# Kernel tuning notes

Hardware: AMD Instinct MI355X
Metric: run time of the kernel (lower is better)

The kernel has to match this reference:

```python
import jax
import jax.numpy as jnp
from jax import lax

D_MODEL = 1024
BATCH = 8
SEQ = 2048
DEPTH = 4
DEC_BATCH = 128
DEC_SEQ = 4

N_MEM = 256
RW_HEADS = 12
RW_HEAD = 64
D_RW = RW_HEADS * RW_HEAD
W_LORA = 64
A_LORA = 64
V_LORA = 32
G_LORA = 128
RW_COLS = 3 * D_RW + W_LORA + A_LORA + G_LORA
GN_EPS = 64e-5
LRU_BLOCKS = 12
LRU_BW = 64
D_LRU = LRU_BLOCKS * LRU_BW
CONV_W = 4
LRU_C = 8.0
XA_HEADS = 4
XA_HEAD = 128
D_XA = XA_HEADS * XA_HEAD
N_BRANCH = 3
D_IN = RW_COLS + 2 * D_LRU + D_XA + N_BRANCH * D_MODEL
IN_SPLITS = (RW_COLS, RW_COLS + D_LRU, RW_COLS + 2 * D_LRU, RW_COLS + 2 * D_LRU + D_XA)
RW_SPLITS = (D_RW, 2 * D_RW, 3 * D_RW, 3 * D_RW + W_LORA, 3 * D_RW + W_LORA + A_LORA)
D_FF = ((-(-8 * D_MODEL // 3) + 255) // 256) * 256
ALPHA = (2 * DEPTH) ** 0.25
BETA = (8 * DEPTH) ** -0.25
LN_EPS = 1e-5


f32 = jnp.float32


def _layer_norm(x, g, b, eps=LN_EPS):
    xf = x.astype(f32)
    mu = jnp.mean(xf, axis=-1, keepdims=True)
    var = jnp.mean(jnp.square(xf - mu), axis=-1, keepdims=True)
    return ((xf - mu) * lax.rsqrt(var + eps) * g.astype(f32) + b.astype(f32)).astype(x.dtype)


def _token_shift(p, prev, mu):
    p_prev = jnp.concatenate([prev[:, None].astype(p.dtype), p[:, :-1]], axis=1)
    return p + (p_prev - p) * mu


def _wkv7_scan(r, decay, k, v, kk, a, s0):
    def step(S, inp):
        r_t, w_t, k_t, v_t, kk_t, a_t = inp
        sa = jnp.einsum('bhvk,bhk->bhv', S, -kk_t)
        S = (S * w_t[:, :, None, :] + sa[..., None] * (kk_t * a_t)[:, :, None, :]
             + v_t[..., None] * k_t[:, :, None, :])
        y = jnp.einsum('bhvk,bhk->bhv', S, r_t)
        return S, y
    xs = tuple(jnp.moveaxis(t.astype(f32), 1, 0) for t in (r, decay, k, v, kk, a))
    S, ys = lax.scan(step, s0.astype(f32), xs)
    return jnp.moveaxis(ys, 0, 1), S


def _rwkv7_branch(l, p_rw, shift_prev, s0, v_first, P):
    B, T, _ = p_rw.shape
    xs = _token_shift(p_rw, shift_prev, P['rw_mu'][l])
    r, k, v, wd, ad, gd = jnp.split(xs, RW_SPLITS, axis=-1)
    w = -jax.nn.softplus(-(P['rw_w0'][l] + jnp.tanh(wd) @ P['rw_w2'][l])) - 0.5
    decay = jnp.exp(-jnp.exp(w.astype(f32)))
    a = jax.nn.sigmoid(P['rw_a0'][l] + ad @ P['rw_a2'][l])
    g = jax.nn.sigmoid(gd) @ P['rw_g2'][l]
    if l == 0:
        v_first = v
    else:
        j = l - 1
        v = v + (v_first - v) * jax.nn.sigmoid(P['rw_v0'][j] + (v @ P['rw_v1'][j]) @ P['rw_v2'][j])
    heads = lambda t: t.reshape(B, T, RW_HEADS, RW_HEAD)
    kk = heads(k * P['rw_kk'][l]).astype(f32)
    kk = kk / jnp.maximum(jnp.sqrt(jnp.sum(kk * kk, axis=-1, keepdims=True)), 1e-12)
    k = k * (1 + (a - 1) * P['rw_ka'][l])
    rh, kh, vh = heads(r), heads(k), heads(v)
    y, s_new = _wkv7_scan(rh, heads(decay), kh, vh, kk, heads(a), s0)
    y = _layer_norm(y.astype(p_rw.dtype), P['rw_gn_g'][l].reshape(RW_HEADS, RW_HEAD),
                    P['rw_gn_b'][l].reshape(RW_HEADS, RW_HEAD), GN_EPS)
    bonus = jnp.sum(rh * kh * P['rw_rk'][l], axis=-1, keepdims=True) * vh
    out = ((y + bonus).reshape(B, T, D_RW) * g) @ P['w_rw_out'][l]
    return out, v_first, s_new.astype(p_rw.dtype)


def _lin_combine(c1, c2):
    a1, u1 = c1
    a2, u2 = c2
    return a1 * a2, a2 * u1 + u2


def _rglru_branch(l, p_lx, p_lg, conv_buf, h0, P):
    B, T, _ = p_lx.shape
    xpad = jnp.concatenate([conv_buf.astype(p_lx.dtype), p_lx], axis=1)
    w = P['lru_conv_w'][l]
    xc = P['lru_conv_b'][l] + w[CONV_W - 1] * p_lx
    for j in range(CONV_W - 1):
        xc = xc + w[j] * xpad[:, j:j + T]
    xh = xc.reshape(B, T, LRU_BLOCKS, LRU_BW)
    rg = jax.nn.sigmoid(jnp.einsum('btni,nij->btnj', xh, P['lru_w_rg'][l])
                        + P['lru_b_rg'][l].reshape(LRU_BLOCKS, LRU_BW))
    ig = jax.nn.sigmoid(jnp.einsum('btni,nij->btnj', xh, P['lru_w_ig'][l])
                        + P['lru_b_ig'][l].reshape(LRU_BLOCKS, LRU_BW))
    log_a = -LRU_C * rg.astype(f32) * jax.nn.softplus(
        -P['lru_lambda'][l].astype(f32)).reshape(LRU_BLOCKS, LRU_BW)
    a = jnp.exp(log_a).reshape(B, T, D_LRU)
    u = (jnp.sqrt(-jnp.expm1(2.0 * log_a)) * (ig * xh).astype(f32)).reshape(B, T, D_LRU)
    a_cum, u_cum = lax.associative_scan(_lin_combine, (a, u), axis=1)
    h = a_cum * h0.astype(f32)[:, None] + u_cum
    out = (h.astype(p_lg.dtype) * jax.nn.gelu(p_lg)) @ P['w_lru_out'][l]
    return out, xpad[:, T:], h[:, -1].astype(p_lx.dtype)


def _memory_branch(l, q, mem_k, mem_v, P):
    B, T, _ = q.shape
    qh = q.reshape(B, T, XA_HEADS, XA_HEAD)
    s = jnp.einsum('bthd,bmhd->bhtm', qh, mem_k.astype(q.dtype)).astype(f32) * (XA_HEAD ** -0.5)
    p = jax.nn.softmax(s, axis=-1).astype(q.dtype)
    o = jnp.einsum('bhtm,bmhd->bthd', p, mem_v.astype(q.dtype)).reshape(B, T, D_XA)
    return o @ P['w_xa_out'][l]


def _layer(l, x, mem_k, mem_v, shift_prev, s0, conv_buf, h0, v_first, P):
    proj = x @ P['w_in'][l]
    p_rw, p_lx, p_lg, q, gates = jnp.split(proj, IN_SPLITS, axis=-1)
    o_rw, v_first, s_new = _rwkv7_branch(l, p_rw, shift_prev, s0, v_first, P)
    o_lru, conv_new, h_new = _rglru_branch(l, p_lx, p_lg, conv_buf, h0, P)
    o_xa = _memory_branch(l, q, mem_k, mem_v, P)
    g_rw, g_lru, g_xa = jnp.split(jax.nn.sigmoid(gates), N_BRANCH, axis=-1)
    mix = (g_rw * o_rw + g_lru * o_lru + g_xa * o_xa) @ P['w_o'][l]
    x = _layer_norm(ALPHA * x + mix, P['ln1_g'][l], P['ln1_b'][l])
    u, gt = jnp.split(x @ P['w_ffn_in'][l], 2, axis=-1)
    ffn = (jax.nn.silu(gt) * u) @ P['w_ffn_out'][l]
    x = _layer_norm(ALPHA * x + ffn, P['ln2_g'][l], P['ln2_b'][l])
    return x, v_first, p_rw[:, -1], s_new, conv_new, h_new


def _trunk(x, mem_k, mem_v, shift, wkv, conv, h, P):
    v_first = None
    n_sh, n_wkv, n_conv, n_h = [], [], [], []
    for l in range(DEPTH):
        x, v_first, s_sh, s_wkv, s_conv, s_h = _layer(
            l, x, mem_k[l], mem_v[l], shift[l], wkv[l], conv[l], h[l], v_first, P)
        n_sh.append(s_sh)
        n_wkv.append(s_wkv)
        n_conv.append(s_conv)
        n_h.append(s_h)
    return x, jnp.stack(n_sh), jnp.stack(n_wkv), jnp.stack(n_conv), jnp.stack(n_h)


def _nrm(k, shape, scale):
    return jax.random.normal(k, shape, f32) * scale


def setup_inputs(seed: int = 0) -> dict:
    key = jax.random.key(seed)
    ks = iter(jax.random.split(key, 48))
    nk = lambda: next(ks)
    u_lam = jax.random.uniform(nk(), (DEPTH, D_LRU), f32, 0.9, 0.999)
    s_lam = u_lam ** (1.0 / LRU_C)
    d = {}
    d['x_prompt'] = _nrm(nk(), (BATCH, SEQ, D_MODEL), 1.0)
    d['x_sample'] = _nrm(nk(), (DEC_BATCH, DEC_SEQ, D_MODEL), 1.0)
    d['mem_prompt'] = _nrm(nk(), (BATCH, N_MEM, D_MODEL), 1.0)
    d['state_rwkv_shift'] = _nrm(nk(), (DEPTH, DEC_BATCH, RW_COLS), 1.0)
    d['state_rwkv_wkv'] = _nrm(nk(), (DEPTH, DEC_BATCH, RW_HEADS, RW_HEAD, RW_HEAD), 0.3)
    d['state_lru_conv'] = _nrm(nk(), (DEPTH, DEC_BATCH, CONV_W - 1, D_LRU), 1.0)
    d['state_lru_h'] = _nrm(nk(), (DEPTH, DEC_BATCH, D_LRU), 0.5)
    d['cache_mem_k'] = _nrm(nk(), (DEPTH, DEC_BATCH, N_MEM, XA_HEADS, XA_HEAD), 1.0)
    d['cache_mem_v'] = _nrm(nk(), (DEPTH, DEC_BATCH, N_MEM, XA_HEADS, XA_HEAD), 1.0)
    d['w_in'] = _nrm(nk(), (DEPTH, D_MODEL, D_IN), D_MODEL ** -0.5)
    d['rw_mu'] = jax.random.uniform(nk(), (DEPTH, RW_COLS), f32, 0.0, 1.0)
    d['rw_w0'] = jax.random.uniform(nk(), (DEPTH, D_RW), f32, -4.0, 1.0)
    d['rw_w2'] = _nrm(nk(), (DEPTH, W_LORA, D_RW), 0.5 * W_LORA ** -0.5)
    d['rw_a0'] = _nrm(nk(), (DEPTH, D_RW), 0.5)
    d['rw_a2'] = _nrm(nk(), (DEPTH, A_LORA, D_RW), A_LORA ** -0.5)
    d['rw_g2'] = _nrm(nk(), (DEPTH, G_LORA, D_RW), G_LORA ** -0.5)
    d['rw_v0'] = _nrm(nk(), (DEPTH - 1, D_RW), 0.5)
    d['rw_v1'] = _nrm(nk(), (DEPTH - 1, D_RW, V_LORA), D_RW ** -0.5)
    d['rw_v2'] = _nrm(nk(), (DEPTH - 1, V_LORA, D_RW), V_LORA ** -0.5)
    d['rw_kk'] = 0.85 + _nrm(nk(), (DEPTH, D_RW), 0.05)
    d['rw_ka'] = 1.0 + _nrm(nk(), (DEPTH, D_RW), 0.05)
    d['rw_rk'] = _nrm(nk(), (DEPTH, RW_HEADS, RW_HEAD), 0.1)
    d['rw_gn_g'] = 1.0 + _nrm(nk(), (DEPTH, D_RW), 0.02)
    d['rw_gn_b'] = _nrm(nk(), (DEPTH, D_RW), 0.02)
    d['w_rw_out'] = _nrm(nk(), (DEPTH, D_RW, D_MODEL), D_RW ** -0.5)
    d['lru_conv_w'] = _nrm(nk(), (DEPTH, CONV_W, D_LRU), CONV_W ** -0.5)
    d['lru_conv_b'] = _nrm(nk(), (DEPTH, D_LRU), 0.02)
    d['lru_w_rg'] = _nrm(nk(), (DEPTH, LRU_BLOCKS, LRU_BW, LRU_BW), LRU_BW ** -0.5)
    d['lru_b_rg'] = _nrm(nk(), (DEPTH, D_LRU), 0.1)
    d['lru_w_ig'] = _nrm(nk(), (DEPTH, LRU_BLOCKS, LRU_BW, LRU_BW), LRU_BW ** -0.5)
    d['lru_b_ig'] = _nrm(nk(), (DEPTH, D_LRU), 0.1)
    d['lru_lambda'] = jnp.log(s_lam) - jnp.log1p(-s_lam)
    d['w_lru_out'] = _nrm(nk(), (DEPTH, D_LRU, D_MODEL), D_LRU ** -0.5)
    d['w_mem_kv'] = _nrm(nk(), (DEPTH, D_MODEL, 2 * D_XA), D_MODEL ** -0.5)
    d['w_xa_out'] = _nrm(nk(), (DEPTH, D_XA, D_MODEL), D_XA ** -0.5)
    d['w_o'] = _nrm(nk(), (DEPTH, D_MODEL, D_MODEL), BETA * D_MODEL ** -0.5)
    d['ln1_g'] = 1.0 + _nrm(nk(), (DEPTH, D_MODEL), 0.02)
    d['ln1_b'] = _nrm(nk(), (DEPTH, D_MODEL), 0.02)
    d['w_ffn_in'] = _nrm(nk(), (DEPTH, D_MODEL, 2 * D_FF), D_MODEL ** -0.5)
    d['w_ffn_out'] = _nrm(nk(), (DEPTH, D_FF, D_MODEL), BETA * D_FF ** -0.5)
# ... rest of the reference not shown
```

## Files before the change

### kernel.hip

```cpp
#include <hip/hip_runtime.h>
#include <hip/hip_cooperative_groups.h>
#include <cstdio>
namespace cg = cooperative_groups;

typedef unsigned short bf16_t;
typedef __attribute__((ext_vector_type(8))) short bf16x8;
typedef __attribute__((ext_vector_type(4))) float f32x4;

constexpr int D = 1024, MP = 16384, MS = 512, MT = 16896, NL = 4;
constexpr int DIN = 7680, DRW = 768, DLRU = 768, DXA = 512, DFF = 2816, RWC = 2560;
constexpr int C_LX = 2560, C_LG = 3328, C_Q = 4096, C_G = 4608;
constexpr int NSEQ = 136;
constexpr float ALPHA = 1.681792830507429f;

constexpr size_t O_Y = 0;
constexpr size_t O_SHP = O_Y + (size_t)MT * D;
constexpr size_t O_WKVP = O_SHP + (size_t)NL * 8 * RWC;
constexpr size_t O_CONVP = O_WKVP + (size_t)NL * 8 * 12 * 64 * 64;
constexpr size_t O_HP = O_CONVP + (size_t)NL * 8 * 3 * DLRU;
constexpr size_t O_MKP = O_HP + (size_t)NL * 8 * DLRU;
constexpr size_t O_MVP = O_MKP + (size_t)NL * 8 * 256 * 512;
constexpr size_t O_SHS = O_MVP + (size_t)NL * 8 * 256 * 512;
constexpr size_t O_WKVS = O_SHS + (size_t)NL * 128 * RWC;
constexpr size_t O_CONVS = O_WKVS + (size_t)NL * 128 * 12 * 64 * 64;
// ... 382 lines not shown
  }
  {
    uint2* mb = (uint2*)(ws + B_MEMB);
    const float4* m = (const float4*)p.in[I_MEM];
    const size_t n4 = (size_t)2048 * D / 4;
    for (size_t i = gtid; i < n4; i += gsz) {
      float4 v = m[i];
      uint2 o;
      o.x = (unsigned)f2bf(v.x) | ((unsigned)f2bf(v.y) << 16);
      o.y = (unsigned)f2bf(v.z) | ((unsigned)f2bf(v.w) << 16);
      mb[i] = o;
    }
  }
  {
    bf16_t* v1t = (bf16_t*)(ws + W_V1T);
    const float* v1 = p.in[I_V1];
    for (size_t i = gtid; i < (size_t)3 * 768 * 32; i += gsz) {
      int j = (int)(i / (768 * 32)), r = (int)(i % (768 * 32));
      int n = r / 768, k = r % 768;
      v1t[i] = f2bf(v1[(size_t)j * 768 * 32 + (size_t)k * 32 + n]);
    }
  }
  {
    bf16_t* v2t = (bf16_t*)(ws + W_V2T);
    const float* v2 = p.in[I_V2];
    for (size_t i = gtid; i < (size_t)3 * 768 * 32; i += gsz) {
      int j = (int)(i / (768 * 32)), r = (int)(i % (768 * 32));
      int n = r / 32, k = r % 32;
      v2t[i] = f2bf(v2[(size_t)j * 32 * 768 + (size_t)k * 768 + n]);
    }
  }
}

__device__ void phase_proj(const Params& p, int l, char* lds) {
  const int TX = tid_();
  char* ws = p.ws;
  const bf16_t* xb = (const bf16_t*)(ws + B_XB);
  const bf16_t* wt = (const bf16_t*)(ws + W_IN) + (size_t)l * DIN * D;
  bf16_t* proj = (bf16_t*)(ws + B_PROJ);
  const int lane = TX & 63, wv = TX >> 6, wr = wv >> 1, wc = wv & 1, fr = lane & 15, fq = lane >> 4;
  const int nN = DIN / 128, ntiles = (MT / 128) * nN;
  const int nextra = (l == 0) ? NL * 16 * 8 : 0;
  for (TileIter it = tile_iter(ntiles + nextra); it.L < it.Lend; it.L += it.step) {
    const int tile = it.L;
    f32x4 acc[4][4];
    zero_acc(acc);
    if (tile >= nextra) {
      int tm, tn;
      tile_mn(tile - nextra, MT / 128, nN, tm, tn);
      const int m0 = tm * 128, n0 = tn * 128;
      gemm_main<4, 4>(xb, D, wt, D, D, m0, n0, lds, acc);
#pragma unroll
      for (int mt = 0; mt < 4; ++mt) {
        const int row = m0 + wr * 64 + mt * 16 + fr, col = n0 + wc * 64 + fq * 16;
        uint4* dst = (uint4*)(proj + (size_t)row * DIN + col);
        dst[0] = pack8(acc[mt][0], acc[mt][1]);
        dst[1] = pack8(acc[mt][2], acc[mt][3]);
      }
    } else {
      const int e = tile;
      const int ll = e / 128, r = e % 128;
      const int m0 = (r / 8) * 128, n0 = (r % 8) * 128;
      const bf16_t* memb = (const bf16_t*)(ws + B_MEMB);
      const bf16_t* wm = (const bf16_t*)(ws + W_MEMKV) + (size_t)ll * D * D;
      gemm_main<4, 4>(memb, D, wm, D, D, m0, n0, lds, acc);
      bf16_t* kb = (bf16_t*)(ws + B_KB);
      bf16_t* vtb = (bf16_t*)(ws + B_VTB);
#pragma unroll
      for (int mt = 0; mt < 4; ++mt)
#pragma unroll
        for (int nt = 0; nt < 4; ++nt)
#pragma unroll
          for (int i = 0; i < 4; ++i) {
            int row = m0 + wr * 64 + mt * 16 + fr, col = n0 + wc * 64 + fq * 16 + nt * 4 + i;
            int b = row >> 8, key = row & 255;
            float v = acc[mt][nt][i];
            if (col < 512) {
              p.out[O_MKP + ((size_t)(ll * 8 + b) * 256 + key) * 512 + col] = v;
              kb[((size_t)(ll * 8 + b) * 256 + key) * 512 + col] = f2bf(v);
            } else {
              int c2 = col - 512, h = c2 >> 7, d = c2 & 127;
              p.out[O_MVP + ((size_t)(ll * 8 + b) * 256 + key) * 512 + c2] = v;
              vtb[(((size_t)(ll * 8 + b) * 4 + h) * 128 + d) * 256 + key] = f2bf(v);
            }
          }
    }
  }
}

__device__ __forceinline__ float prw_prev(const Params& p, const bf16_t* proj, int l, int tok, int seq, int t, int c) {
  if (t > 0) return bf2f(proj[(size_t)(tok - 1) * DIN + c]);
  if (seq >= 8) return p.in[I_SSHIFT][((size_t)l * 128 + (seq - 8)) * RWC + c];
  return 0.f;
}
__device__ __forceinline__ float plx_back(const Params& p, const bf16_t* proj, int l, int tok, int seq, int t, int j, int ch) {
  if (t - j >= 0) return bf2f(proj[(size_t)(tok - j) * DIN + C_LX + ch]);
  if (seq >= 8) return p.in[I_SCONV][(((size_t)l * 128 + (seq - 8)) * 3 + (3 + t - j)) * DLRU + ch];
  return 0.f;
}

__device__ __forceinline__ float2 ld_bf2(const bf16_t* p) {
  const unsigned u = *(const unsigned*)p;
  return make_float2(__uint_as_float(u << 16), __uint_as_float(u & 0xffff0000u));
}
__device__ __forceinline__ unsigned pk_bf2(float a, float b) { return (unsigned)f2bf(a) | ((unsigned)f2bf(b) << 16); }
__device__ __forceinline__ float2 prw_prev2(const Params& p, const bf16_t* proj, int l, int tok, int seq, int t, int c) {
  if (t > 0) return ld_bf2(proj + (size_t)(tok - 1) * DIN + c);
  if (seq >= 8) return *(const float2*)(p.in[I_SSHIFT] + ((size_t)l * 128 + (seq - 8)) * RWC + c);
  return make_float2(0.f, 0.f);
}
__device__ __forceinline__ float2 plx_back2(const Params& p, const bf16_t* proj, int l, int tok, int seq, int t, int j, int ch) {
  if (t - j >= 0) return ld_bf2(proj + (size_t)(tok - j) * DIN + C_LX + ch);
  if (seq >= 8) return *(const float2*)(p.in[I_SCONV] + (((size_t)l * 128 + (seq - 8)) * 3 + (3 + t - j)) * DLRU + ch);
  return make_float2(0.f, 0.f);
}

__device__ void phase_prep(const Params& p, int l, char* lds) {
  const int TX = tid_();
  char* ws = p.ws;
// ... 64 lines not shown
    if (l > 0) {
      __syncthreads();
      const bf16_t* v1t = (const bf16_t*)(ws + W_V1T) + (size_t)(l - 1) * 32 * DRW;
      f32x4 acc0 = f32x4{0, 0, 0, 0}, acc1 = acc0;
      const int fo = swz(fr, fq * 16);
#pragma unroll
      for (int kk = 0; kk < 6; ++kk) {
        const int ks = wv * 6 + kk;
        const bf16x8 af = *(const bf16x8*)(lds + ks * 1024 + fo);
        const bf16x8 b0 = *(const bf16x8*)(v1t + (size_t)fr * DRW + ks * 32 + fq * 8);
        const bf16x8 b1 = *(const bf16x8*)(v1t + (size_t)(16 + fr) * DRW + ks * 32 + fq * 8);
        acc0 = MFMA(af, b0, acc0);
        acc1 = MFMA(af, b1, acc1);
      }
      float* red = (float*)(lds + 24576);
#pragma unroll
      for (int i = 0; i < 4; ++i) {
        red[(wv * 16 + fq * 4 + i) * 32 + fr] = acc0[i];
        red[(wv * 16 + fq * 4 + i) * 32 + 16 + fr] = acc1[i];
      }
      __syncthreads();
      {
        const int row = tid >> 4, c2 = (tid & 15) * 2;
        float s0 = 0.f, s1 = 0.f;
#pragma unroll
        for (int w = 0; w < 4; ++w) { s0 += red[(w * 16 + row) * 32 + c2]; s1 += red[(w * 16 + row) * 32 + c2 + 1]; }
        *(unsigned*)(vmid + (size_t)(tokb + row) * 32 + c2) = pk_bf2(s0, s1);
      }
      __syncthreads();
    }
  }
}

__device__ void phase_lora(const Params& p, int l, char* lds) {
  const int TX = tid_();
  char* ws = p.ws;
  const bf16_t* proj = (const bf16_t*)(ws + B_PROJ);
  const bf16_t* L = (const bf16_t*)(ws + B_LBUF);
  const bf16_t* vmid = (const bf16_t*)(ws + B_VMID);
  const bf16_t* XC = (const bf16_t*)(ws + B_ALRU);
  const int lane = TX & 63, wv = TX >> 6, fr = lane & 15, fq = lane >> 4;
  const int NRW = (MT / 128) * 12;
  for (int item = blockIdx.x; item < 2 * NRW; item += gridDim.x) {
    if (item < NRW) {
      const int h = item % 12, tb = (item / 12) * 128 + wv * 32;
      const bf16_t* w2t = (const bf16_t*)(ws + W_W2T) + ((size_t)l * DRW + h * 64) * 64;
      const bf16_t* a2t = (const bf16_t*)(ws + W_A2T) + ((size_t)l * DRW + h * 64) * 64;
      const bf16_t* g2t = (const bf16_t*)(ws + W_G2T) + ((size_t)l * DRW + h * 64) * 128;
      bf16_t* gbuf = (bf16_t*)(ws + B_GBUF);
      {
        f32x4 ag[2][4];
#pragma unroll
        for (int a = 0; a < 2; ++a)
#pragma unroll
          for (int b = 0; b < 4; ++b) ag[a][b] = f32x4{0, 0, 0, 0};
#pragma unroll
        for (int ks = 0; ks < 4; ++ks) {
          bf16x8 af[2], bf_[4];
#pragma unroll
          for (int mt = 0; mt < 2; ++mt) af[mt] = *(const bf16x8*)(L + (size_t)(tb + mt * 16 + fr) * 256 + 128 + ks * 32 + fq * 8);
#pragma unroll
          for (int nt = 0; nt < 4; ++nt) bf_[nt] = *(const bf16x8*)(g2t + (size_t)(nt * 16 + fr) * 128 + ks * 32 + fq * 8);
#pragma unroll
          for (int mt = 0; mt < 2; ++mt)
#pragma unroll
            for (int nt = 0; nt < 4; ++nt) ag[mt][nt] = MFMA(af[mt], bf_[nt], ag[mt][nt]);
        }
#pragma unroll
        for (int mt = 0; mt < 2; ++mt)
#pragma unroll
          for (int nt = 0; nt < 4; ++nt)
#pragma unroll
            for (int i = 0; i < 4; ++i)
              gbuf[(size_t)(tb + mt * 16 + fq * 4 + i) * DRW + h * 64 + nt * 16 + fr] = f2bf(ag[mt][nt][i]);
      }
      f32x4 aw[2][4], aa[2][4], av[2][4];
#pragma unroll
// ... 74 lines not shown
            if (l > 0) {
              float vf = bf2f(vfirst[(size_t)tok * DRW + c]);
              vv[nt] = vx + (vf - vx) * sigmoidf_(v0[nt] + av[mt][nt][i]);
            } else {
              vfirst[(size_t)tok * DRW + c] = f2bf(vx);
              vv[nt] = vx;
            }
            kkr[nt] = kx[nt] * kkp[nt];
            kmod[nt] = kx[nt] * (1.f + (aval[nt] - 1.f) * kap[nt]);
            ss += kkr[nt] * kkr[nt];
            s1 += kkr[nt] * aval[nt] * rr[nt];
            s2 += kmod[nt] * rr[nt];
            s3 += rr[nt] * kmod[nt] * rkp[nt];
          }
          ss = red16_sum(ss); s1 = red16_sum(s1); s2 = red16_sum(s2); s3 = red16_sum(s3);
          const float inv = 1.f / fmaxf(sqrtf(ss), 1e-12f);
          char* so = scan + ((size_t)tok * 12 + h) * 896;
#pragma unroll
          for (int nt = 0; nt < 4; ++nt) {
            const int cc = nt * 16 + fr;
            float kkn = kkr[nt] * inv;
            ((float*)so)[cc] = dec[nt];
            ((bf16_t*)(so + 256))[cc] = f2bf(dec[nt] * rr[nt]);
            ((bf16_t*)(so + 384))[cc] = f2bf(-kkn);
            ((bf16_t*)(so + 512))[cc] = f2bf(kkn * aval[nt]);
            ((bf16_t*)(so + 640))[cc] = f2bf(kmod[nt]);
            ((bf16_t*)(so + 768))[cc] = f2bf(vv[nt]);
          }
          if (fr == 0) {
            float4 cv = make_float4(s1 * inv, s2, s3, 0.f);
            *(float4*)(cbuf + ((size_t)tok * 12 + h) * 4) = cv;
          }
        }
    } else {
      const int it = item - NRW;
      const int nb = it % 12, tb = (it / 12) * 128 + wv * 32;
      const bf16_t* rgt = (const bf16_t*)(ws + W_RGT) + ((size_t)l * 12 + nb) * 4096;
      const bf16_t* igt = (const bf16_t*)(ws + W_IGT) + ((size_t)l * 12 + nb) * 4096;
      f32x4 ar[2][4], ai[2][4];
#pragma unroll
      for (int a = 0; a < 2; ++a)
#pragma unroll
        for (int b = 0; b < 4; ++b) { ar[a][b] = f32x4{0, 0, 0, 0}; ai[a][b] = ar[a][b]; }
#pragma unroll
      for (int ks = 0; ks < 2; ++ks) {
        bf16x8 af[2], b1[4], b2[4];
#pragma unroll
        for (int mt = 0; mt < 2; ++mt) af[mt] = *(const bf16x8*)(XC + (size_t)(tb + mt * 16 + fr) * DLRU + nb * 64 + ks * 32 + fq * 8);
#pragma unroll
        for (int nt = 0; nt < 4; ++nt) {
          b1[nt] = *(const bf16x8*)(rgt + (size_t)(nt * 16 + fr) * 64 + ks * 32 + fq * 8);
          b2[nt] = *(const bf16x8*)(igt + (size_t)(nt * 16 + fr) * 64 + ks * 32 + fq * 8);
        }
#pragma unroll
        for (int mt = 0; mt < 2; ++mt)
#pragma unroll
          for (int nt = 0; nt < 4; ++nt) {
            ar[mt][nt] = MFMA(af[mt], b1[nt], ar[mt][nt]);
            ai[mt][nt] = MFMA(af[mt], b2[nt], ai[mt][nt]);
          }
      }
      float* abuf = (float*)(ws + B_ABUF);
      float* ubuf = (float*)(ws + B_UBUF);
#pragma unroll
      for (int nt = 0; nt < 4; ++nt) {
        const int c = nb * 64 + nt * 16 + fr;
        const float brg = p.in[I_BRG][(size_t)l * DLRU + c], big = p.in[I_BIG][(size_t)l * DLRU + c];
        const float sp = softplusf_(-p.in[I_LAMBDA][(size_t)l * DLRU + c]);
#pragma unroll
        for (int mt = 0; mt < 2; ++mt)
#pragma unroll
          for (int i = 0; i < 4; ++i) {
            const int tok = tb + mt * 16 + fq * 4 + i;
            float rg = sigmoidf_(ar[mt][nt][i] + brg), ig = sigmoidf_(ai[mt][nt][i] + big);
            float la = -8.f * rg * sp;
            float a = __expf(la);
            float xc = ubuf[(size_t)tok * DLRU + c];
            float u = sqrtf(fmaxf(-expm1f(2.f * la), 0.f)) * (ig * xc);
            abuf[(size_t)tok * DLRU + c] = a;
            ubuf[(size_t)tok * DLRU + c] = u;
          }
      }
    }
  }
}

constexpr int STEP_B = 1552;
struct WkvOps { float4 w4, r4, n4, b4, k4; float v; float2 cc; };
__device__ __forceinline__ void wkv_load(WkvOps& o, const char* b, int kq, int vrow) {
  o.w4 = *(const float4*)(b + kq * 16);
  o.r4 = *(const float4*)(b + 256 + kq * 16);
  o.n4 = *(const float4*)(b + 512 + kq * 16);
  o.b4 = *(const float4*)(b + 768 + kq * 16);
  o.k4 = *(const float4*)(b + 1024 + kq * 16);
  o.v = *(const float*)(b + 1280 + vrow * 4);
  o.cc = *(const float2*)(b + 1536);
}
__device__ __forceinline__ void wkv_step(const WkvOps& o, float& S0, float& S1, float& S2, float& S3, float& ykeep, bool keep) {
  float sa = S0 * o.n4.x + S1 * o.n4.y + S2 * o.n4.z + S3 * o.n4.w;
  float z = S0 * o.r4.x + S1 * o.r4.y + S2 * o.r4.z + S3 * o.r4.w;
  sa = red16_sum(sa);
  z = red16_sum(z);
  const float y = z + sa * o.cc.x + o.v * o.cc.y;
  ykeep = keep ? y : ykeep;
  S0 = S0 * o.w4.x + (sa * o.b4.x + o.v * o.k4.x);
  S1 = S1 * o.w4.y + (sa * o.b4.y + o.v * o.k4.y);
  S2 = S2 * o.w4.z + (sa * o.b4.z + o.v * o.k4.z);
  S3 = S3 * o.w4.w + (sa * o.b4.w + o.v * o.k4.w);
}

struct WkvStage { uint4 st[4]; float4 cst; };
__device__ __forceinline__ void wkv_stage_load(WkvStage& g, const char* scan, const float* cbuf, int tid, int tok0, int h, int c, int T) {
  const int ns = min(16, T - c * 16);
#pragma unroll
// ... 323 lines not shown
  constexpr int N_WKVP = 96 * 4, N_LRUP = 8 * 24, N_ATTP = 1024, N_WKVS = 128 * 12, N_LRUS = 384, N_ATTS = 512;
  constexpr int E1 = N_WKVP, E2 = E1 + N_LRUP, E3 = E2 + N_ATTP, E4 = E3 + N_WKVS, E5 = E4 + N_LRUS, E6 = E5 + N_ATTS;
  for (;;) {
    __syncthreads();
    if (TX == 0) *s_item = atomicAdd(cnt, 1);
    __syncthreads();
    const int it = *s_item;
    if (it >= E6) break;
    if (it < E1) {
      const int qt = it & 3, bh = it >> 2;
      wkv_scan_item(p, l, bh / 12, bh % 12, qt, lds);
    } else if (it < E2) {
      const int j = it - E1;
      lru_scan_prompt_item(p, l, j / 24, j % 24, lds);
    } else if (it < E3) {
      const int j = it - E2;
      attn_prompt_item(p, l, j >> 7, (j >> 5) & 3, j & 31, lds);
    } else if (it < E4) {
      const int j = it - E3;
      wkv_scan_item(p, l, 8 + j / 12, j % 12, -1, lds);
    } else if (it < E5) {
      const int j = it - E4;
      lru_scan_item(p, l, 8 + j / 3, j % 3);
    } else {
      const int j = it - E5;
      attn_sample_item(p, l, j >> 2, j & 3, lds);
    }
  }
}

__device__ void phase_post(const Params& p, int l) {
  const int TX = tid_();
  char* ws = p.ws;
  const int tid = TX, lane = tid & 63, wv = tid >> 6;
  const float* ybuf = (const float*)(ws + B_YBUF);
  const float* cbuf = (const float*)(ws + B_CBUF);
  const bf16_t* gbuf = (const bf16_t*)(ws + B_GBUF);
  const char* scan = ws + B_SCAN;
  const float* hbuf = (const float*)(ws + B_UBUF);
  const bf16_t* proj = (const bf16_t*)(ws + B_PROJ);
  bf16_t* arw = (bf16_t*)(ws + B_ARW);
  bf16_t* alru = (bf16_t*)(ws + B_ALRU);
  const float* gng = p.in[I_GNG] + (size_t)l * DRW;
  const float* gnb = p.in[I_GNB] + (size_t)l * DRW;
  for (int tok = blockIdx.x; tok < MT; tok += gridDim.x) {
#pragma unroll
    for (int hh = 0; hh < 3; ++hh) {
      const int h = wv + hh * 4, c = h * 64 + lane;
      const float y = ybuf[(size_t)tok * DRW + c];
      const float mean = wave_sum(y) * (1.f / 64.f);
      const float d = y - mean;
      const float var = wave_sum(d * d) * (1.f / 64.f);
      const float yn = d * rsqrtf(var + 64e-5f) * gng[c] + gnb[c];
      const float c3 = cbuf[((size_t)tok * 12 + h) * 4 + 2];
      const float v = bf2f(((const bf16_t*)(scan + ((size_t)tok * 12 + h) * 896 + 768))[lane]);
      const float g = bf2f(gbuf[(size_t)tok * DRW + c]);
      arw[(size_t)tok * DRW + c] = f2bf((yn + c3 * v) * g);
    }
    for (int c = tid; c < DLRU; c += 256) {
      const float hv = hbuf[(size_t)tok * DLRU + c];
      const float x = bf2f(proj[(size_t)tok * DIN + C_LG + c]);
      const float ge = 0.5f * x * (1.f + tanhf(0.7978845608028654f * (x + 0.044715f * x * x * x)));
      alru[(size_t)tok * DLRU + c] = f2bf(hv * ge);
    }
  }
}

__device__ void phase_merge(const Params& p, int l, char* lds) {
  const int TX = tid_();
  char* ws = p.ws;
  const bf16_t* proj = (const bf16_t*)(ws + B_PROJ);
  bf16_t* mixin = (bf16_t*)(ws + B_MIXIN);
  const int lane = TX & 63, wv = TX >> 6, wr = wv >> 1, wc = wv & 1, fr = lane & 15, fq = lane >> 4;
  const int ntiles = (MT / 128) * 16;
  for (TileIter it = tile_iter(ntiles); it.L < it.Lend; it.L += it.step) {
    int tm, tn;
    tile_mn(it.L, MT / 128, 16, tm, tn);
    const int m0 = tm * 128, n0 = tn * 64;
    f32x4 sum[4][2], acc[4][2];
    zero_acc(sum);
#pragma unroll 1
    for (int br = 0; br < 3; ++br) {
      zero_acc(acc);
      const bf16_t* A; const bf16_t* Bt; int K;
      if (br == 0) { A = (const bf16_t*)(ws + B_ARW); Bt = (const bf16_t*)(ws + W_RWOUT) + (size_t)l * D * DRW; K = DRW; }
      else if (br == 1) { A = (const bf16_t*)(ws + B_ALRU); Bt = (const bf16_t*)(ws + W_LRUOUT) + (size_t)l * D * DLRU; K = DLRU; }
      else { A = (const bf16_t*)(ws + B_AXA); Bt = (const bf16_t*)(ws + W_XAOUT) + (size_t)l * D * DXA; K = DXA; }
      gemm_main<4, 2>(A, K, Bt, K, K, m0, n0, lds, acc);
#pragma unroll
      for (int mt = 0; mt < 4; ++mt) {
        const int row = m0 + wr * 64 + mt * 16 + fr, col = n0 + wc * 32 + fq * 8;
        const uint4 gq = *(const uint4*)(proj + (size_t)row * DIN + C_G + br * D + col);
        const unsigned gw[4] = {gq.x, gq.y, gq.z, gq.w};
#pragma unroll
        for (int nt = 0; nt < 2; ++nt)
#pragma unroll
          for (int i = 0; i < 4; ++i) {
            const unsigned w = gw[nt * 2 + (i >> 1)];
            const float gv = __uint_as_float((i & 1) ? (w & 0xffff0000u) : (w << 16));
            sum[mt][nt][i] += sigmoidf_(gv) * acc[mt][nt][i];
          }
      }
    }
#pragma unroll
    for (int mt = 0; mt < 4; ++mt) {
      const int row = m0 + wr * 64 + mt * 16 + fr, col = n0 + wc * 32 + fq * 8;
      *(uint4*)(mixin + (size_t)row * D + col) = pack8(sum[mt][0], sum[mt][1]);
    }
  }
}

__device__ void phase_resid_gemm(const Params& p, const bf16_t* A, const bf16_t* Bt, int K, char* lds) {
  const int TX = tid_();
  char* ws = p.ws;
  const float* xf = (const float*)(ws + B_XF);
  float* t = p.out + O_Y;
  const int lane = TX & 63, wv = TX >> 6, wr = wv >> 1, wc = wv & 1, fr = lane & 15, fq = lane >> 4;
  const int ntiles = (MT / 128) * 8;
  for (TileIter it = tile_iter(ntiles); it.L < it.Lend; it.L += it.step) {
    int tm, tn;
    tile_mn(it.L, MT / 128, 8, tm, tn);
    const int m0 = tm * 128, n0 = tn * 128;
    f32x4 acc[4][4];
    zero_acc(acc);
    gemm_main<4, 4>(A, K, Bt, K, K, m0, n0, lds, acc);
#pragma unroll
    for (int mt = 0; mt < 4; ++mt) {
      const int row = m0 + wr * 64 + mt * 16 + fr, col = n0 + wc * 64 + fq * 16;
      const float4* xs = (const float4*)(xf + (size_t)row * D + col);
      float4* ts = (float4*)(t + (size_t)row * D + col);
#pragma unroll
      for (int nt = 0; nt < 4; ++nt) {
        const float4 xv = xs[nt];
        ts[nt] = make_float4(ALPHA * xv.x + acc[mt][nt][0], ALPHA * xv.y + acc[mt][nt][1], ALPHA * xv.z + acc[mt][nt][2], ALPHA * xv.w + acc[mt][nt][3]);
      }
    }
  }
}

__device__ void phase_ln(const Params& p, const float* g, const float* bta, bool final_out) {
  const int TX = tid_();
  char* ws = p.ws;
  const int lane = TX & 63, wv = TX >> 6;
  float* t = p.out + O_Y;
  float* xf = (float*)(ws + B_XF);
  bf16_t* xb = (bf16_t*)(ws + B_XB);
  for (int r4 = blockIdx.x; r4 < MT / 4; r4 += gridDim.x) {
    const int row = r4 * 4 + wv;
    float4 v[4];
    float s = 0.f;
#pragma unroll
    for (int j = 0; j < 4; ++j) {
      v[j] = *(const float4*)(t + (size_t)row * D + j * 256 + lane * 4);
      s += v[j].x + v[j].y + v[j].z + v[j].w;
    }
    const float mean = wave_sum(s) * (1.f / 1024.f);
    float q = 0.f;
#pragma unroll
    for (int j = 0; j < 4; ++j) {
      v[j].x -= mean; v[j].y -= mean; v[j].z -= mean; v[j].w -= mean;
      q += v[j].x * v[j].x + v[j].y * v[j].y + v[j].z * v[j].z + v[j].w * v[j].w;
    }
    const float rstd = rsqrtf(wave_sum(q) * (1.f / 1024.f) + 1e-5f);
#pragma unroll
    for (int j = 0; j < 4; ++j) {
      const int c = j * 256 + lane * 4;
      const float4 gg = *(const float4*)(g + c), bb = *(const float4*)(bta + c);
      float4 o;
      o.x = v[j].x * rstd * gg.x + bb.x; o.y = v[j].y * rstd * gg.y + bb.y;
      o.z = v[j].z * rstd * gg.z + bb.z; o.w = v[j].w * rstd * gg.w + bb.w;
      if (final_out) {
        *(float4*)(t + (size_t)row * D + c) = o;
      } else {
        *(float4*)(xf + (size_t)row * D + c) = o;
        uint2 ob;
        ob.x = (unsigned)f2bf(o.x) | ((unsigned)f2bf(o.y) << 16);
        ob.y = (unsigned)f2bf(o.z) | ((unsigned)f2bf(o.w) << 16);
        *(uint2*)(xb + (size_t)row * D + c) = ob;
      }
    }
  }
}

__device__ void phase_ffn_in(const Params& p, int l, char* lds) {
  const int TX = tid_();
  char* ws = p.ws;
  const bf16_t* xb = (const bf16_t*)(ws + B_XB);
  const bf16_t* wt = (const bf16_t*)(ws + W_FFNIN) + (size_t)l * 2 * DFF * D;
  bf16_t* act = (bf16_t*)(ws + B_ACT);
  const int lane = TX & 63, wv = TX >> 6, wr = wv >> 1, wc = wv & 1, fr = lane & 15, fq = lane >> 4;
  const int nN = 2 * DFF / 128, ntiles = (MT / 128) * nN;
  for (TileIter it = tile_iter(ntiles); it.L < it.Lend; it.L += it.step) {
    int tm, tn;
    tile_mn(it.L, MT / 128, nN, tm, tn);
    const int m0 = tm * 128, n0 = tn * 128;
    f32x4 acc[4][4];
    zero_acc(acc);
    gemm_main<4, 4>(xb, D, wt, D, D, m0, n0, lds, acc);
    const int jb = (n0 + wc * 64 + fq * 16) / 2;
#pragma unroll
    for (int mt = 0; mt < 4; ++mt) {
      const int row = m0 + wr * 64 + mt * 16 + fr;
      f32x4 o0, o1;
#pragma unroll
      for (int i = 0; i < 4; ++i) {
        const float g0 = acc[mt][2][i], g1 = acc[mt][3][i];
        o0[i] = g0 * sigmoidf_(g0) * acc[mt][0][i];
        o1[i] = g1 * sigmoidf_(g1) * acc[mt][1][i];
      }
      *(uint4*)(act + (size_t)row * DFF + jb) = pack8(o0, o1);
    }
  }
}

__global__ void __launch_bounds__(256, 2) fwd_megakernel(Params p) {
  cg::grid_group grid = cg::this_grid();
  __shared__ __attribute__((aligned(1024))) char lds[LDS_BYTES];
  __shared__ int s_item;
  __shared__ uint4 xb_words;
  char* ws = p.ws;
  if (threadIdx.x == 0) xb_words = make_uint4(0u, 0u, 0u, 0u);
  __syncthreads();
  XcdBarrier xb = xcd_barrier_post((unsigned*)(ws + B_BAR), (volatile LAS unsigned*)&xb_words);
  constexpr int NPH = 1 + NL * 11;
#pragma unroll 1
  for (int ph = 0; ph < NPH; ++ph) {
    int phl = ph;
    asm volatile("" : "+s"(phl));
    if (phl == 0) {
      phase_convert(p, lds);
    } else {
      const int l = (phl - 1) / 11, k = (phl - 1) % 11;
      switch (k) {
        case 0: phase_proj(p, l, lds); break;
        case 1: phase_prep(p, l, lds); break;
        case 2: phase_lora(p, l, lds); break;
        case 3: phase_mix(p, l, lds, &s_item); break;
        case 4: phase_post(p, l); break;
        case 5: phase_merge(p, l, lds); break;
        case 6: phase_resid_gemm(p, (const bf16_t*)(ws + B_MIXIN), (const bf16_t*)(ws + W_O) + (size_t)l * D * D, D, lds); break;
        case 7: phase_ln(p, p.in[I_LN1G] + (size_t)l * D, p.in[I_LN1B] + (size_t)l * D, false); break;
        case 8: phase_ffn_in(p, l, lds); break;
        case 9: phase_resid_gemm(p, (const bf16_t*)(ws + B_ACT), (const bf16_t*)(ws + W_FFNOUT) + (size_t)l * D * DFF, DFF, lds); break;
        default: phase_ln(p, p.in[I_LN2G] + (size_t)l * D, p.in[I_LN2B] + (size_t)l * D, l == NL - 1); break;
// ... 32 lines not shown
```

Measured before the change: 10.15 ms.

## Overlap next-tile GEMM prologue with epilogue and vectorize LRU/post phases

Splits the GEMM into a prologue and a loop in the projection, residual and FFN-in phases, so the next tile's initial loads are issued before the current tile's epilogue stores. This hides global-load latency between tiles. Separately, the LRU gate computation swaps the MFMA operands so each lane owns four contiguous channels, and the post phase is rewritten so bias, state and output accesses are float4/uint2 wide. The post phase also uses an exp-based tanh for GeLU. The LoRA loop is split into two loops, and the changes add register pressure and rely on gemm_prologue/gemm_loop helpers defined elsewhere.

```diff
diff --git a/kernel.hip b/kernel.hip
--- a/kernel.hip
+++ b/kernel.hip
@@ -438,24 +438,44 @@
   }
 }
 
+struct ProjTile { const bf16_t* A; const bf16_t* Bt; int m0, n0, ll; bool main; };
+__device__ __forceinline__ ProjTile proj_tile(const Params& p, int l, int tile, int nextra) {
+  char* ws = p.ws;
+  ProjTile t;
+  if (tile >= nextra) {
+    int tm, tn;
+    tile_mn(tile - nextra, MT / 128, DIN / 128, tm, tn);
+    t.A = (const bf16_t*)(ws + B_XB); t.Bt = (const bf16_t*)(ws + W_IN) + (size_t)l * DIN * D;
+    t.m0 = tm * 128; t.n0 = tn * 128; t.ll = l; t.main = true;
+  } else {
+    const int ll = tile / 128, r = tile % 128;
+    t.A = (const bf16_t*)(ws + B_MEMB); t.Bt = (const bf16_t*)(ws + W_MEMKV) + (size_t)ll * D * D;
+    t.m0 = (r / 8) * 128; t.n0 = (r % 8) * 128; t.ll = ll; t.main = false;
+  }
+  return t;
+}
+
 __device__ void phase_proj(const Params& p, int l, char* lds) {
   const int TX = tid_();
   char* ws = p.ws;
-  const bf16_t* xb = (const bf16_t*)(ws + B_XB);
-  const bf16_t* wt = (const bf16_t*)(ws + W_IN) + (size_t)l * DIN * D;
   bf16_t* proj = (bf16_t*)(ws + B_PROJ);
   const int lane = TX & 63, wv = TX >> 6, wr = wv >> 1, wc = wv & 1, fr = lane & 15, fq = lane >> 4;
-  const int nN = DIN / 128, ntiles = (MT / 128) * nN;
+  const int ntiles = (MT / 128) * (DIN / 128);
   const int nextra = (l == 0) ? NL * 16 * 8 : 0;
-  for (TileIter it = tile_iter(ntiles + nextra); it.L < it.Lend; it.L += it.step) {
-    const int tile = it.L;
+  TileIter it = tile_iter(ntiles + nextra);
+  bool have = it.L < it.Lend;
+  ProjTile cur;
+  if (have) { cur = proj_tile(p, l, it.L, nextra); gemm_prologue<4, 4>(cur.A, D, cur.Bt, D, cur.m0, cur.n0, lds); }
+  while (have) {
     f32x4 acc[4][4];
     zero_acc(acc);
-    if (tile >= nextra) {
-      int tm, tn;
-      tile_mn(tile - nextra, MT / 128, nN, tm, tn);
-      const int m0 = tm * 128, n0 = tn * 128;
-      gemm_main<4, 4>(xb, D, wt, D, D, m0, n0, lds, acc);
+    gemm_loop<4, 4>(cur.A, D, cur.Bt, D, D, cur.m0, cur.n0, lds, acc);
+    const int Ln = it.L + it.step;
+    const bool hn = Ln < it.Lend;
+    ProjTile nxt = cur;
+    if (hn) { nxt = proj_tile(p, l, Ln, nextra); gemm_prologue<4, 4>(nxt.A, D, nxt.Bt, D, nxt.m0, nxt.n0, lds); }
+    const int m0 = cur.m0, n0 = cur.n0;
+    if (cur.main) {
 #pragma unroll
       for (int mt = 0; mt < 4; ++mt) {
         const int row = m0 + wr * 64 + mt * 16 + fr, col = n0 + wc * 64 + fq * 16;
@@ -464,12 +484,7 @@
         dst[1] = pack8(acc[mt][2], acc[mt][3]);
       }
     } else {
-      const int e = tile;
-      const int ll = e / 128, r = e % 128;
-      const int m0 = (r / 8) * 128, n0 = (r % 8) * 128;
-      const bf16_t* memb = (const bf16_t*)(ws + B_MEMB);
-      const bf16_t* wm = (const bf16_t*)(ws + W_MEMKV) + (size_t)ll * D * D;
-      gemm_main<4, 4>(memb, D, wm, D, D, m0, n0, lds, acc);
+      const int ll = cur.ll;
       bf16_t* kb = (bf16_t*)(ws + B_KB);
       bf16_t* vtb = (bf16_t*)(ws + B_VTB);
 #pragma unroll
@@ -491,6 +506,7 @@
             }
           }
     }
+    it.L = Ln; have = hn; cur = nxt;
   }
 }
 
@@ -621,6 +637,20 @@
   }
 }
 
+__device__ __forceinline__ void unpack4(const uint2 q, float (&o)[4]) {
+  o[0] = __uint_as_float(q.x << 16); o[1] = __uint_as_float(q.x & 0xffff0000u);
+  o[2] = __uint_as_float(q.y << 16); o[3] = __uint_as_float(q.y & 0xffff0000u);
+}
+__device__ __forceinline__ void prw_prev4(const Params& p, const bf16_t* proj, int l, int tok, int seq, int t, int c, float (&o)[4]) {
+  if (t > 0) { unpack4(*(const uint2*)(proj + (size_t)(tok - 1) * DIN + c), o); return; }
+  if (seq >= 8) {
+    const float4 s = *(const float4*)(p.in[I_SSHIFT] + ((size_t)l * 128 + (seq - 8)) * RWC + c);
+    o[0] = s.x; o[1] = s.y; o[2] = s.z; o[3] = s.w;
+    return;
+  }
+  o[0] = 0.f; o[1] = 0.f; o[2] = 0.f; o[3] = 0.f;
+}
+
 __device__ void phase_lora(const Params& p, int l, char* lds) {
   const int TX = tid_();
   char* ws = p.ws;
@@ -628,10 +658,12 @@
   const bf16_t* L = (const bf16_t*)(ws + B_LBUF);
   const bf16_t* vmid = (const bf16_t*)(ws + B_VMID);
   const bf16_t* XC = (const bf16_t*)(ws + B_ALRU);
-  const int lane = TX & 63, wv = TX >> 6, fr = lane & 15, fq = lane >> 4;
   const int NRW = (MT / 128) * 12;
-  for (int item = blockIdx.x; item < 2 * NRW; item += gridDim.x) {
-    if (item < NRW) {
+  for (int item = blockIdx.x; item < NRW; item += gridDim.x) {
+    int txl = TX;
+    asm volatile("" : "+v"(txl));
+    const int lane = txl & 63, wv = txl >> 6, fr = lane & 15, fq = lane >> 4;
+    {
       const int h = item % 12, tb = (item / 12) * 128 + wv * 32;
       const bf16_t* w2t = (const bf16_t*)(ws + W_W2T) + ((size_t)l * DRW + h * 64) * 64;
       const bf16_t* a2t = (const bf16_t*)(ws + W_A2T) + ((size_t)l * DRW + h * 64) * 64;
@@ -772,11 +804,18 @@
             *(float4*)(cbuf + ((size_t)tok * 12 + h) * 4) = cv;
           }
         }
-    } else {
+    }
+  }
+  for (int item = NRW + (int)blockIdx.x; item < 2 * NRW; item += gridDim.x) {
+    int txl = TX;
+    asm volatile("" : "+v"(txl));
+    const int lane = txl & 63, wv = txl >> 6, fr = lane & 15, fq = lane >> 4;
+    {
       const int it = item - NRW;
       const int nb = it % 12, tb = (it / 12) * 128 + wv * 32;
       const bf16_t* rgt = (const bf16_t*)(ws + W_RGT) + ((size_t)l * 12 + nb) * 4096;
       const bf16_t* igt = (const bf16_t*)(ws + W_IGT) + ((size_t)l * 12 + nb) * 4096;
+      const int wrow0 = (fr >> 2) * 16 + (fr & 3);
       f32x4 ar[2][4], ai[2][4];
 #pragma unroll
       for (int a = 0; a < 2; ++a)
@@ -789,37 +828,42 @@
         for (int mt = 0; mt < 2; ++mt) af[mt] = *(const bf16x8*)(XC + (size_t)(tb + mt * 16 + fr) * DLRU + nb * 64 + ks * 32 + fq * 8);
 #pragma unroll
         for (int nt = 0; nt < 4; ++nt) {
-          b1[nt] = *(const bf16x8*)(rgt + (size_t)(nt * 16 + fr) * 64 + ks * 32 + fq * 8);
-          b2[nt] = *(const bf16x8*)(igt + (size_t)(nt * 16 + fr) * 64 + ks * 32 + fq * 8);
+          b1[nt] = *(const bf16x8*)(rgt + (size_t)(wrow0 + nt * 4) * 64 + ks * 32 + fq * 8);
+          b2[nt] = *(const bf16x8*)(igt + (size_t)(wrow0 + nt * 4) * 64 + ks * 32 + fq * 8);
         }
 #pragma unroll
         for (int mt = 0; mt < 2; ++mt)
 #pragma unroll
           for (int nt = 0; nt < 4; ++nt) {
-            ar[mt][nt] = MFMA(af[mt], b1[nt], ar[mt][nt]);
-            ai[mt][nt] = MFMA(af[mt], b2[nt], ai[mt][nt]);
+            ar[mt][nt] = MFMA(b1[nt], af[mt], ar[mt][nt]);
+            ai[mt][nt] = MFMA(b2[nt], af[mt], ai[mt][nt]);
           }
       }
       float* abuf = (float*)(ws + B_ABUF);
       float* ubuf = (float*)(ws + B_UBUF);
 #pragma unroll
       for (int nt = 0; nt < 4; ++nt) {
-        const int c = nb * 64 + nt * 16 + fr;
-        const float brg = p.in[I_BRG][(size_t)l * DLRU + c], big = p.in[I_BIG][(size_t)l * DLRU + c];
-        const float sp = softplusf_(-p.in[I_LAMBDA][(size_t)l * DLRU + c]);
-#pragma unroll
-        for (int mt = 0; mt < 2; ++mt)
+        const int c = nb * 64 + fq * 16 + nt * 4;
+        const float4 brq = *(const float4*)(p.in[I_BRG] + (size_t)l * DLRU + c), biq = *(const float4*)(p.in[I_BIG] + (size_t)l * DLRU + c);
+        const float4 lmq = *(const float4*)(p.in[I_LAMBDA] + (size_t)l * DLRU + c);
+        const float br_[4] = {brq.x, brq.y, brq.z, brq.w}, bi_[4] = {biq.x, biq.y, biq.z, biq.w};
+        const float sp_[4] = {softplusf_(-lmq.x), softplusf_(-lmq.y), softplusf_(-lmq.z), softplusf_(-lmq.w)};
+#pragma unroll
+        for (int mt = 0; mt < 2; ++mt) {
+          const int tok = tb + mt * 16 + fr;
+          const float4 xq = *(const float4*)(ubuf + (size_t)tok * DLRU + c);
+          const float xc_[4] = {xq.x, xq.y, xq.z, xq.w};
+          float ao[4], uo[4];
 #pragma unroll
           for (int i = 0; i < 4; ++i) {
-            const int tok = tb + mt * 16 + fq * 4 + i;
-            float rg = sigmoidf_(ar[mt][nt][i] + brg), ig = sigmoidf_(ai[mt][nt][i] + big);
-            float la = -8.f * rg * sp;
-            float a = __expf(la);
-            float xc = ubuf[(size_t)tok * DLRU + c];
-            float u = sqrtf(fmaxf(-expm1f(2.f * la), 0.f)) * (ig * xc);
-            abuf[(size_t)tok * DLRU + c] = a;
-            ubuf[(size_t)tok * DLRU + c] = u;
+            const float rg = sigmoidf_(ar[mt][nt][i] + br_[i]), ig = sigmoidf_(ai[mt][nt][i] + bi_[i]);
+            const float la = -8.f * rg * sp_[i];
+            ao[i] = __expf(la);
+            uo[i] = sqrtf(fmaxf(-expm1f(2.f * la), 0.f)) * (ig * xc_[i]);
           }
+          *(float4*)(abuf + (size_t)tok * DLRU + c) = make_float4(ao[0], ao[1], ao[2], ao[3]);
+          *(float4*)(ubuf + (size_t)tok * DLRU + c) = make_float4(uo[0], uo[1], uo[2], uo[3]);
+        }
       }
     }
   }
@@ -1209,7 +1253,7 @@
 __device__ void phase_post(const Params& p, int l) {
   const int TX = tid_();
   char* ws = p.ws;
-  const int tid = TX, lane = tid & 63, wv = tid >> 6;
+  const int lane = TX & 63, wv = TX >> 6;
   const float* ybuf = (const float*)(ws + B_YBUF);
   const float* cbuf = (const float*)(ws + B_CBUF);
   const bf16_t* gbuf = (const bf16_t*)(ws + B_GBUF);
@@ -1220,25 +1264,42 @@
   bf16_t* alru = (bf16_t*)(ws + B_ALRU);
   const float* gng = p.in[I_GNG] + (size_t)l * DRW;
   const float* gnb = p.in[I_GNB] + (size_t)l * DRW;
-  for (int tok = blockIdx.x; tok < MT; tok += gridDim.x) {
-#pragma unroll
-    for (int hh = 0; hh < 3; ++hh) {
-      const int h = wv + hh * 4, c = h * 64 + lane;
-      const float y = ybuf[(size_t)tok * DRW + c];
-      const float mean = wave_sum(y) * (1.f / 64.f);
-      const float d = y - mean;
-      const float var = wave_sum(d * d) * (1.f / 64.f);
-      const float yn = d * rsqrtf(var + 64e-5f) * gng[c] + gnb[c];
+  for (int t4 = blockIdx.x; t4 < MT / 4; t4 += gridDim.x) {
+    const int tok = t4 * 4 + wv;
+#pragma unroll
+    for (int ps = 0; ps < 3; ++ps) {
+      const int c = ps * 256 + lane * 4, h = c >> 6;
+      const float4 y = *(const float4*)(ybuf + (size_t)tok * DRW + c);
+      const float mean = red16_sum(y.x + y.y + y.z + y.w) * (1.f / 64.f);
+      const float d0 = y.x - mean, d1 = y.y - mean, d2 = y.z - mean, d3 = y.w - mean;
+      const float var = red16_sum(d0 * d0 + d1 * d1 + d2 * d2 + d3 * d3) * (1.f / 64.f);
+      const float rs = rsqrtf(var + 64e-5f);
+      const float4 gg = *(const float4*)(gng + c), gb = *(const float4*)(gnb + c);
       const float c3 = cbuf[((size_t)tok * 12 + h) * 4 + 2];
-      const float v = bf2f(((const bf16_t*)(scan + ((size_t)tok * 12 + h) * 896 + 768))[lane]);
-      const float g = bf2f(gbuf[(size_t)tok * DRW + c]);
-      arw[(size_t)tok * DRW + c] = f2bf((yn + c3 * v) * g);
-    }
-    for (int c = tid; c < DLRU; c += 256) {
-      const float hv = hbuf[(size_t)tok * DLRU + c];
-      const float x = bf2f(proj[(size_t)tok * DIN + C_LG + c]);
-      const float ge = 0.5f * x * (1.f + tanhf(0.7978845608028654f * (x + 0.044715f * x * x * x)));
-      alru[(size_t)tok * DLRU + c] = f2bf(hv * ge);
+      const uint2 vq = *(const uint2*)(scan + ((size_t)tok * 12 + h) * 896 + 768 + (c & 63) * 2);
+      const uint2 gq = *(const uint2*)(gbuf + (size_t)tok * DRW + c);
+      const float v0 = __uint_as_float(vq.x << 16), v1 = __uint_as_float(vq.x & 0xffff0000u);
+      const float v2 = __uint_as_float(vq.y << 16), v3 = __uint_as_float(vq.y & 0xffff0000u);
+      const float g0 = __uint_as_float(gq.x << 16), g1 = __uint_as_float(gq.x & 0xffff0000u);
+      const float g2 = __uint_as_float(gq.y << 16), g3 = __uint_as_float(gq.y & 0xffff0000u);
+      uint2 o;
+      o.x = pk_bf2((d0 * rs * gg.x + gb.x + c3 * v0) * g0, (d1 * rs * gg.y + gb.y + c3 * v1) * g1);
+      o.y = pk_bf2((d2 * rs * gg.z + gb.z + c3 * v2) * g2, (d3 * rs * gg.w + gb.w + c3 * v3) * g3);
+      *(uint2*)(arw + (size_t)tok * DRW + c) = o;
+      const float4 hv = *(const float4*)(hbuf + (size_t)tok * DLRU + c);
+      const uint2 xq = *(const uint2*)(proj + (size_t)tok * DIN + C_LG + c);
+      float x[4] = {__uint_as_float(xq.x << 16), __uint_as_float(xq.x & 0xffff0000u), __uint_as_float(xq.y << 16), __uint_as_float(xq.y & 0xffff0000u)};
+      float ge[4];
+#pragma unroll
+      for (int i = 0; i < 4; ++i) {
+        const float u = 0.7978845608028654f * (x[i] + 0.044715f * x[i] * x[i] * x[i]);
+        const float th = 1.f - 2.f / (1.f + __expf(2.f * u));
+        ge[i] = 0.5f * x[i] * (1.f + th);
+      }
+      uint2 o2;
+      o2.x = pk_bf2(hv.x * ge[0], hv.y * ge[1]);
+      o2.y = pk_bf2(hv.z * ge[2], hv.w * ge[3]);
+      *(uint2*)(alru + (size_t)tok * DLRU + c) = o2;
     }
   }
 }
@@ -1294,24 +1355,34 @@
   float* t = p.out + O_Y;
   const int lane = TX & 63, wv = TX >> 6, wr = wv >> 1, wc = wv & 1, fr = lane & 15, fq = lane >> 4;
   const int ntiles = (MT / 128) * 8;
-  for (TileIter it = tile_iter(ntiles); it.L < it.Lend; it.L += it.step) {
-    int tm, tn;
-    tile_mn(it.L, MT / 128, 8, tm, tn);
-    const int m0 = tm * 128, n0 = tn * 128;
+  TileIter it = tile_iter(ntiles);
+  bool have = it.L < it.Lend;
+  int m0 = 0, n0 = 0;
+  if (have) { int tm, tn; tile_mn(it.L, MT / 128, 8, tm, tn); m0 = tm * 128; n0 = tn * 128; gemm_prologue<4, 4>(A, K, Bt, K, m0, n0, lds); }
+  while (have) {
     f32x4 acc[4][4];
     zero_acc(acc);
-    gemm_main<4, 4>(A, K, Bt, K, K, m0, n0, lds, acc);
+    gemm_loop<4, 4>(A, K, Bt, K, K, m0, n0, lds, acc);
+    float4 xv[4][4];
 #pragma unroll
     for (int mt = 0; mt < 4; ++mt) {
-      const int row = m0 + wr * 64 + mt * 16 + fr, col = n0 + wc * 64 + fq * 16;
-      const float4* xs = (const float4*)(xf + (size_t)row * D + col);
-      float4* ts = (float4*)(t + (size_t)row * D + col);
-#pragma unroll
-      for (int nt = 0; nt < 4; ++nt) {
-        const float4 xv = xs[nt];
-        ts[nt] = make_float4(ALPHA * xv.x + acc[mt][nt][0], ALPHA * xv.y + acc[mt][nt][1], ALPHA * xv.z + acc[mt][nt][2], ALPHA * xv.w + acc[mt][nt][3]);
-      }
-    }
+      const float4* xs = (const float4*)(xf + (size_t)(m0 + wr * 64 + mt * 16 + fr) * D + n0 + wc * 64 + fq * 16);
+#pragma unroll
+      for (int nt = 0; nt < 4; ++nt) xv[mt][nt] = xs[nt];
+    }
+    const int Ln = it.L + it.step;
+    const bool hn = Ln < it.Lend;
+    int m1 = m0, n1 = n0;
+    if (hn) { int tm, tn; tile_mn(Ln, MT / 128, 8, tm, tn); m1 = tm * 128; n1 = tn * 128; gemm_prologue<4, 4>(A, K, Bt, K, m1, n1, lds); }
+#pragma unroll
+    for (int mt = 0; mt < 4; ++mt) {
+      float4* ts = (float4*)(t + (size_t)(m0 + wr * 64 + mt * 16 + fr) * D + n0 + wc * 64 + fq * 16);
+#pragma unroll
+      for (int nt = 0; nt < 4; ++nt)
+        ts[nt] = make_float4(ALPHA * xv[mt][nt].x + acc[mt][nt][0], ALPHA * xv[mt][nt].y + acc[mt][nt][1],
+                             ALPHA * xv[mt][nt].z + acc[mt][nt][2], ALPHA * xv[mt][nt].w + acc[mt][nt][3]);
+    }
+    it.L = Ln; have = hn; m0 = m1; n0 = n1;
   }
 }
 
@@ -1367,13 +1438,18 @@
   bf16_t* act = (bf16_t*)(ws + B_ACT);
   const int lane = TX & 63, wv = TX >> 6, wr = wv >> 1, wc = wv & 1, fr = lane & 15, fq = lane >> 4;
   const int nN = 2 * DFF / 128, ntiles = (MT / 128) * nN;
-  for (TileIter it = tile_iter(ntiles); it.L < it.Lend; it.L += it.step) {
-    int tm, tn;
-    tile_mn(it.L, MT / 128, nN, tm, tn);
-    const int m0 = tm * 128, n0 = tn * 128;
+  TileIter it = tile_iter(ntiles);
+  bool have = it.L < it.Lend;
+  int m0 = 0, n0 = 0;
+  if (have) { int tm, tn; tile_mn(it.L, MT / 128, nN, tm, tn); m0 = tm * 128; n0 = tn * 128; gemm_prologue<4, 4>(xb, D, wt, D, m0, n0, lds); }
+  while (have) {
     f32x4 acc[4][4];
     zero_acc(acc);
-    gemm_main<4, 4>(xb, D, wt, D, D, m0, n0, lds, acc);
+    gemm_loop<4, 4>(xb, D, wt, D, D, m0, n0, lds, acc);
+    const int Ln = it.L + it.step;
+    const bool hn = Ln < it.Lend;
+    int m1 = m0, n1 = n0;
+    if (hn) { int tm, tn; tile_mn(Ln, MT / 128, nN, tm, tn); m1 = tm * 128; n1 = tn * 128; gemm_prologue<4, 4>(xb, D, wt, D, m1, n1, lds); }
     const int jb = (n0 + wc * 64 + fq * 16) / 2;
 #pragma unroll
     for (int mt = 0; mt < 4; ++mt) {
@@ -1387,6 +1463,7 @@
       }
       *(uint4*)(act + (size_t)row * DFF + jb) = pack8(o0, o1);
     }
+    it.L = Ln; have = hn; m0 = m1; n0 = n1;
   }
 }
 
```

Measured after the change: 9.615 ms. -5.3%, faster.
